# Optimization experiments

Hardware: AMD Instinct MI355X
Metric: run time of the kernel (lower is better)

Reference implementation:

```python
"""Hybrid decoder trunk: 4 interleaved layers alternating two causal token mixers.

Layer i uses mixer (i mod 2): even layers = widened short gated convolution mixer (LFM2 style),
odd layers = widened dilated sliding-window attention (LongNet mixture of dilations) with QK-norm
and a T5 relative-position bias table shared by all attention layers. Each layer is a single
pre-RMSNorm residual sub-layer whose branch carries a Mamba-style SiLU gate path.

Inputs:  x (BATCH, SEQ, D_MODEL) float32 plus per-layer weights (see setup_inputs).
Output:  (BATCH, SEQ, D_MODEL) residual stream after DEPTH layers.
"""
import math
import jax, jax.numpy as jnp
from jax import lax

D_MODEL = 1024
BATCH = 4
SEQ = 4096
DEPTH = 4

N_MIXERS = 2
CONV_EXPAND = 2
CONV_WIDTH = D_MODEL * CONV_EXPAND
CONV_K = 3
HEAD_DIM = 64
HEADS_PER_GROUP = D_MODEL // HEAD_DIM
DILATED_GROUPS = ((128, 1), (512, 4), (2048, 16))
N_GROUPS = len(DILATED_GROUPS)
ATTN_WIDTH = HEADS_PER_GROUP * HEAD_DIM
QKV_COLS = N_GROUPS * 3 * ATTN_WIDTH
BLOCK = 128
N_BUCKETS = 32
MAX_DISTANCE = 2048
EPS = 1e-6
N_CONV_LAYERS = (DEPTH + 1) // 2
N_ATTN_LAYERS = DEPTH // 2


def rms_norm(x, g):
    xf = x.astype(jnp.float32)
    y = xf * lax.rsqrt(jnp.mean(xf * xf, axis=-1, keepdims=True) + EPS)
    return (y * g.astype(jnp.float32)).astype(x.dtype)


def t5_bucket(dist):
    """Causal T5 bucket of a non-negative token distance (int32)."""
    max_exact = N_BUCKETS // 2
    d = jnp.maximum(dist, 1).astype(jnp.float32)
    large = max_exact + (jnp.log(d / max_exact) / math.log(MAX_DISTANCE / max_exact)
                         * (N_BUCKETS - max_exact)).astype(jnp.int32)
    large = jnp.minimum(large, N_BUCKETS - 1)
    return jnp.where(dist < max_exact, dist, large)


def short_conv_mixer(h, w_in, w_conv, w_out):
    """y = W_out( silu(z) * B * conv3(C * u) ), causal depthwise width-3 conv.
    h: (B,S,D); w_in: (D, 4*E); w_conv: (K, E); w_out: (E, D)."""
    S = h.shape[1]
    proj = h @ w_in
    b_gate, c_gate, u, z = jnp.split(proj, 4, axis=-1)
    v = c_gate * u
    vp = jnp.pad(v, ((0, 0), (CONV_K - 1, 0), (0, 0)))
    conv = sum(w_conv[k] * vp[:, k:k + S] for k in range(CONV_K))
    y = b_gate * conv * jax.nn.silu(z)
    return y @ w_out


def dilated_group_attention(q, k, v, bias_tab, window, dilation):
    """Causal dilated sliding-window attention for one head group.
    Query t attends to keys t - dilation*j, j = 0..window/dilation, gathered by stride:
    the sequence is split into `dilation` residue classes, each a dense sub-sequence on which
    the pattern is a causal local window, evaluated with banded 128-query blocks.
    q,k,v: (B,S,H,Dh); bias_tab: (N_BUCKETS, H).
    Returns out (B,S,H,Dh) and log softmax denominator lse (B,S,H) in float32."""
    B, S, H, Dh = q.shape
    L = S // dilation
    nb = -(-L // BLOCK)
    Lp = nb * BLOCK
    span = window // dilation

    def to_sub(t):
        t = t.reshape(B, L, dilation, H, Dh).transpose(0, 2, 3, 1, 4)
        t = jnp.pad(t, ((0, 0), (0, 0), (0, 0), (0, Lp - L), (0, 0)))
        return t.reshape(B, dilation, H, nb, BLOCK, Dh)

    def band(t):
        prev = jnp.pad(t, ((0, 0), (0, 0), (0, 0), (1, 0), (0, 0), (0, 0)))[:, :, :, :-1]
        return jnp.concatenate([prev, t], axis=4)

    qs = to_sub(q)
    kb = band(to_sub(k))
    vb = band(to_sub(v))
    logits = jnp.einsum('brhnqd,brhnkd->brhnqk', qs, kb).astype(jnp.float32) * (HEAD_DIM ** -0.5)

    a = jnp.arange(BLOCK)[:, None]
    kk = jnp.arange(2 * BLOCK)[None, :]
    step = BLOCK + a - kk
    blk = jnp.arange(nb)[:, None, None]
    key_pos = (blk - 1) * BLOCK + kk[None]
    valid = (step >= 0) & (step <= span) & (key_pos >= 0)
    bucket = t5_bucket(jnp.clip(step, 0, span) * dilation)
    bias = bias_tab.astype(jnp.float32)[bucket].transpose(2, 0, 1)[:, None]

    logits = jnp.where(valid, logits + bias, -jnp.inf)
    lse = jax.nn.logsumexp(logits, axis=-1)
    probs = jnp.exp(logits - lse[..., None])
    out = jnp.einsum('brhnqk,brhnkd->brhnqd', probs.astype(v.dtype), vb)

    out = out.reshape(B, dilation, H, Lp, Dh)[:, :, :, :L]
    out = out.transpose(0, 3, 1, 2, 4).reshape(B, S, H, Dh)
    lse = lse.reshape(B, dilation, H, Lp)[:, :, :, :L]
    lse = lse.transpose(0, 3, 1, 2).reshape(B, S, H)
    return out, lse


def dilated_attention_mixer(h, w_in, q_gain, k_gain, w_out, rel_bias):
    """Single combined projection -> 3 dilation groups (q,k,v each) + SiLU gate path.
    Group outputs of the same head slot are merged weighted by their softmax denominators.
    h: (B,S,D); w_in: (D, QKV_COLS + ATTN_WIDTH); q_gain/k_gain: (G, Dh);
    w_out: (ATTN_WIDTH, D); rel_bias: (N_BUCKETS, G*H)."""
    B, S, _ = h.shape
    proj = h @ w_in
    qkv = proj[..., :QKV_COLS].reshape(B, S, N_GROUPS, 3, HEADS_PER_GROUP, HEAD_DIM)
    z = proj[..., QKV_COLS:]
    outs, lses = [], []
    for g, (window, dilation) in enumerate(DILATED_GROUPS):
        q = rms_norm(qkv[:, :, g, 0], q_gain[g])
        k = rms_norm(qkv[:, :, g, 1], k_gain[g])
        bias_g = rel_bias[:, g * HEADS_PER_GROUP:(g + 1) * HEADS_PER_GROUP]
        o, l = dilated_group_attention(q, k, qkv[:, :, g, 2], bias_g, window, dilation)
        outs.append(o)
        lses.append(l)
    alpha = jax.nn.softmax(jnp.stack(lses, axis=0), axis=0)
    o = jnp.sum(alpha[..., None] * jnp.stack(outs, axis=0).astype(jnp.float32), axis=0)
    y = o.reshape(B, S, ATTN_WIDTH).astype(h.dtype) * jax.nn.silu(z)
    return y @ w_out


def setup_inputs(seed: int = 0) -> dict:
    key = jax.random.key(seed)
    ks = jax.random.split(key, 12)
    f32 = jnp.float32
    nc, na = N_CONV_LAYERS, N_ATTN_LAYERS
    x = jax.random.normal(ks[0], (BATCH, SEQ, D_MODEL), f32)
    conv_norm = 1.0 + 0.1 * jax.random.normal(ks[1], (nc, D_MODEL), f32)
    conv_w_in = jax.random.normal(ks[2], (nc, D_MODEL, 4 * CONV_WIDTH), f32) * D_MODEL ** -0.5
    conv_w = jax.random.normal(ks[3], (nc, CONV_K, CONV_WIDTH), f32) * CONV_K ** -0.5
    conv_w_out = jax.random.normal(ks[4], (nc, CONV_WIDTH, D_MODEL), f32) * CONV_WIDTH ** -0.5
    attn_norm = 1.0 + 0.1 * jax.random.normal(ks[5], (na, D_MODEL), f32)
    attn_w_in = jax.random.normal(ks[6], (na, D_MODEL, QKV_COLS + ATTN_WIDTH), f32) * D_MODEL ** -0.5
    attn_q_gain = 1.0 + 0.1 * jax.random.normal(ks[7], (na, N_GROUPS, HEAD_DIM), f32)
    attn_k_gain = 1.0 + 0.1 * jax.random.normal(ks[8], (na, N_GROUPS, HEAD_DIM), f32)
    attn_w_out = jax.random.normal(ks[9], (na, ATTN_WIDTH, D_MODEL), f32) * ATTN_WIDTH ** -0.5
    rel_bias = 0.5 * jax.random.normal(ks[10], (N_BUCKETS, N_GROUPS * HEADS_PER_GROUP), f32)
    return {"x": x, "conv_norm": conv_norm, "conv_w_in": conv_w_in, "conv_w": conv_w,
            "conv_w_out": conv_w_out, "attn_norm": attn_norm, "attn_w_in": attn_w_in,
            "attn_q_gain": attn_q_gain, "attn_k_gain": attn_k_gain, "attn_w_out": attn_w_out,
            "rel_bias": rel_bias}


def reference(x, conv_norm, conv_w_in, conv_w, conv_w_out, attn_norm, attn_w_in,
              attn_q_gain, attn_k_gain, attn_w_out, rel_bias):
    for i in range(DEPTH):
        j = i // N_MIXERS
        if i % N_MIXERS == 0:
            h = rms_norm(x, conv_norm[j])
            x = x + short_conv_mixer(h, conv_w_in[j], conv_w[j], conv_w_out[j])
        else:
            h = rms_norm(x, attn_norm[j])
            x = x + dilated_attention_mixer(h, attn_w_in[j], attn_q_gain[j], attn_k_gain[j],
                                            attn_w_out[j], rel_bias)
    return x
```

## Files before the change

kernel.hip:

```cpp
#include <hip/hip_runtime.h>
#include <cstdio>
#include <cstdint>
#include <cmath>
namespace pg8 {
#define PG8_LAS __attribute__((address_space(3)))
typedef unsigned short bf16_t;
typedef short bf16x8 __attribute__((ext_vector_type(8)));
typedef float f32x4 __attribute__((ext_vector_type(4)));
typedef unsigned u32x4 __attribute__((ext_vector_type(4)));
constexpr int BM = 256, BK = 64, HALF = 128, HTB = HALF * BK * 2  , STAGE_BYTES = 8 * HTB, NXCD = 8, WGM = 8;

__host__ __device__ __forceinline__ int lds_byte(int r, int c) { const int st = (r >> 4) * 2 + (c >> 5), rr = r & 15, cc = c & 31, ob = rr * 64 + cc * 2; return st * 1024 + (ob ^ (((ob >> 9) & 1) << 5)); }
__host__ __device__ __forceinline__ void stage_rc(int b, int& R, int& C) { const int st = b / 1024, sb = b % 1024, swz = sb ^ (((sb >> 9) & 1) << 5); R = (st >> 1) * 16 + swz / 64; C = (st & 1) * 32 + (swz % 64) / 2; }
__host__ __device__ __forceinline__ int perm32(int rho) { const int n = rho >> 4, i = rho & 15; return 8 * (i >> 2) + 4 * n + (i & 3); }

struct Unit { int pm, pn; };
struct Gemm { const bf16_t* A; const bf16_t* Bt; int M, N, K; };

struct StaticOrder {
    int nM, nN, nwg, G, c;
    __host__ __device__ void init(int M, int N, int G_, int c_) { nM = M / BM; nN = N / BM; nwg = nM * nN; G = G_; c = c_; }
    __host__ __device__ bool next(int i, Unit& u) const {
        const long L = (long)i * G + c; if (L >= nwg) return false;
        int wgid = (int)L; { const int q = nwg / NXCD, r = nwg % NXCD, xcd = wgid % NXCD, off = wgid / NXCD; wgid = (xcd < r ? xcd * (q + 1) : r * (q + 1) + (xcd - r) * q) + off; }
// ... 441 lines not shown
                for (int n = 0; n < 2; ++n) {
                    *(f32x4*)(xout + off + bj * 128 + n * 16) = xn[bj][n];
                    v2u w; w.x = pk2(xn[bj][n][0], xn[bj][n][1]); w.y = pk2(xn[bj][n][2], xn[bj][n][3]);
                    *(v2u*)(xb + off + bj * 128 + n * 16) = w;
                }
            ss += __shfl_xor(ss, 16); ss += __shfl_xor(ss, 32);
            if (fq == 0) ssq[(size_t)(u.pm * 256 + ai * 128 + wr * 64 + m * 16 + fr) * 16 + u.pn * 4 + wc] = ss;
        }
    }
};
template <int MODE> struct ResidB {
    static constexpr bool PERM = false, AFTER_DRAIN = false, DUP = false;
    const float* xin; float* xout; bf16_t* xb; float* ssq; bf16_t* xbw;
    template <class Sched> __device__ __forceinline__ void begin(LAS unsigned char*, const Sched&, int) const {}
    __device__ __forceinline__ void operator()(const f32x4 (&acc)[2][2][4][2], const Unit& u, int wr, int wc, int fr, int fq, int) const {
        const int col0 = u.pn * 256 + wc * 32 + 4 * fq;
        const size_t off0 = (size_t)(u.pm * 256 + wr * 64 + fr) * DM + col0;
        if constexpr (MODE == 0) {
            f32x4 pre[4][2][2];
#pragma unroll
            for (int i = 0; i < 4; ++i)
#pragma unroll
                for (int bj = 0; bj < 2; ++bj)
#pragma unroll
                    for (int n = 0; n < 2; ++n) pre[i][bj][n] = *(const f32x4*)(xin + off0 + (size_t)(16 * i) * DM + bj * 128 + n * 16);
#pragma unroll
            for (int i = 0; i < 8; ++i) {
                const int ai = i >> 2, m = i & 3;
                const size_t off = off0 + (size_t)(ai * 128 + m * 16) * DM;
                float ss = 0.f; f32x4 xn[2][2];
#pragma unroll
                for (int bj = 0; bj < 2; ++bj)
#pragma unroll
                    for (int n = 0; n < 2; ++n) { xn[bj][n] = pre[i & 3][bj][n] + acc[ai][bj][m][n]; const f32x4 t = xn[bj][n]; ss += (t[0] * t[0] + t[1] * t[1]) + (t[2] * t[2] + t[3] * t[3]); }
                if (i < 4) {
#pragma unroll
                    for (int bj = 0; bj < 2; ++bj)
#pragma unroll
                        for (int n = 0; n < 2; ++n) pre[i & 3][bj][n] = *(const f32x4*)(xin + off + (size_t)128 * DM + bj * 128 + n * 16);
                }
#pragma unroll
                for (int bj = 0; bj < 2; ++bj)
#pragma unroll
                    for (int n = 0; n < 2; ++n) { v2u w; w.x = pk2(xn[bj][n][0], xn[bj][n][1]); w.y = pk2(xn[bj][n][2], xn[bj][n][3]); *(v2u*)(xbw + off + bj * 128 + n * 16) = w; }
                ss += __shfl_xor(ss, 16); ss += __shfl_xor(ss, 32);
                if (fq == 0) ssq[(size_t)(u.pm * 256 + ai * 128 + wr * 64 + m * 16 + fr) * 16 + u.pn * 4 + wc] = ss;
            }
        } else {
            v2u pre[8][2][2];
#pragma unroll
            for (int i = 0; i < 8; ++i)
#pragma unroll
                for (int bj = 0; bj < 2; ++bj)
#pragma unroll
                    for (int n = 0; n < 2; ++n) pre[i][bj][n] = EP_LD((const v2u*)(xb + off0 + (size_t)((i >> 2) * 128 + (i & 3) * 16) * DM + bj * 128 + n * 16));
#pragma unroll
            for (int i = 0; i < 8; ++i) {
                const int ai = i >> 2, m = i & 3;
                const size_t off = off0 + (size_t)(ai * 128 + m * 16) * DM;
                float ss = 0.f;
#pragma unroll
                for (int bj = 0; bj < 2; ++bj)
#pragma unroll
                    for (int n = 0; n < 2; ++n) {
                        const v2u p = pre[i][bj][n];
                        const f32x4 t = (f32x4){bflo(p.x), bfhi(p.x), bflo(p.y), bfhi(p.y)} + acc[ai][bj][m][n];
                        if constexpr (MODE == 2) { *(f32x4*)(xout + off + bj * 128 + n * 16) = t; }
                        else { ss += (t[0] * t[0] + t[1] * t[1]) + (t[2] * t[2] + t[3] * t[3]); v2u w; w.x = pk2(t[0], t[1]); w.y = pk2(t[2], t[3]); *(v2u*)(xbw + off + bj * 128 + n * 16) = w; }
                    }
                if constexpr (MODE != 2) {
                    ss += __shfl_xor(ss, 16); ss += __shfl_xor(ss, 32);
                    if (fq == 0) ssq[(size_t)(u.pm * 256 + ai * 128 + wr * 64 + m * 16 + fr) * 16 + u.pn * 4 + wc] = ss;
                }
            }
        }
    }
};
struct QKV {
    static constexpr bool PERM = true, AFTER_DRAIN = false, DUP = (DUP_EPI != 0);
    const float* ssq; bf16_t* Q; bf16_t* K; bf16_t* Vv; const float* qg; const float* kg; LAS unsigned char* lds0; int sh; bf16_t* scratch = nullptr; bool probe = false;
    __device__ __forceinline__ void set_probe() { probe = true; }
    template <class Sched> __device__ __forceinline__ void begin(LAS unsigned char* lds, const Sched& S, int tid) const {
        fill_rstab(lds, ssq, S, tid);
        if (tid < 128) ((LAS float*)(lds + GTAB_OFF))[tid] = tid < 64 ? qg[tid] * QSCALE : kg[tid - 64];
    }
    __device__ __forceinline__ void operator()(const f32x4 (&acc)[2][2][4][2], const Unit& u, int wr, int wc, int fr, int fq, int ui) const {
        const int which = u.pn >> 2, h = (u.pn & 3) * 4 + wc;
        bf16_t* base = Q + (ptrdiff_t)(which == 1) * (K - Q) + (ptrdiff_t)(which == 2) * (Vv - Q);
        const LAS float* gp = (const LAS float*)(lds0 + GTAB_OFF) + (which == 1 ? 64 : 0); const float gsc = 1.0f; const bool nrm = which < 2;
        const f32x4 g00 = *(const LAS f32x4*)(gp + 8 * fq), g01 = *(const LAS f32x4*)(gp + 8 * fq + 4), g10 = *(const LAS f32x4*)(gp + 32 + 8 * fq), g11 = *(const LAS f32x4*)(gp + 32 + 8 * fq + 4);
        float rsv[2][4]; tab_rs(lds0, ui, wr, fr, rsv);
#pragma unroll
        for (int ai = 0; ai < 2; ++ai)
#pragma unroll
            for (int m = 0; m < 4; ++m) {
                const int row = u.pm * 256 + ai * 128 + wr * 64 + m * 16 + fr;
                const float rs = rsv[ai][m];
                f32x4 v[2][2]; float ss = 0.f;
#pragma unroll
                for (int bj = 0; bj < 2; ++bj)
#pragma unroll
                    for (int n = 0; n < 2; ++n) { v[bj][n] = acc[ai][bj][m][n] * rs; const f32x4 t = v[bj][n]; ss += (t[0] * t[0] + t[1] * t[1]) + (t[2] * t[2] + t[3] * t[3]); }
                ss += __shfl_xor(ss, 16); ss += __shfl_xor(ss, 32);
                const float rn = gsc * __builtin_amdgcn_rsqf(ss * (1.0f / HD) + EPS);
#pragma unroll
                for (int bj = 0; bj < 2; ++bj) {
                    f32x4 a = v[bj][0], b = v[bj][1];
                    if (nrm) { a = a * (bj == 0 ? g00 : g10) * rn; b = b * (bj == 0 ? g01 : g11) * rn; }
                    v4u w; w.x = pk2(a[0], a[1]); w.y = pk2(a[2], a[3]); w.z = pk2(b[0], b[1]); w.w = pk2(b[2], b[3]);
                    #if DUP_EPI == 2
                    if (probe) st16(scratch + (size_t)blockIdx.x * 65536 + (size_t)(row & 255) * 256 + (h & 3) * 64 + 32 * bj + 8 * fq, w); else
#endif
                    st16(base + hm_row(row, h, sh) + 32 * bj + 8 * fq, w);
                }
            }
    }
};
struct ZMerge {
    static constexpr bool PERM = true, AFTER_DRAIN = false, DUP = false;
    const float* ssq; const bf16_t* O0; const bf16_t* O1; const bf16_t* O2; const float* lse; bf16_t* Y; LAS unsigned char* lds0;
    struct RowIn { v4u a[2], b[2], c[2]; float l0, l1, l2; };
    __device__ __forceinline__ void load_row(RowIn& r, int row, int h, int fq) const {
        const size_t off0 = hm_row(row, h, 0) + 8 * fq, off1 = hm_row(row, h, 2) + 8 * fq, off2 = hm_row(row, h, 4) + 8 * fq;
        r.l0 = lse[((size_t)0 * MROWS + row) * 16 + h]; r.l1 = lse[((size_t)1 * MROWS + row) * 16 + h]; r.l2 = lse[((size_t)2 * MROWS + row) * 16 + h];
#pragma unroll
        for (int bj = 0; bj < 2; ++bj) { r.a[bj] = EP_LD((const v4u*)(O0 + off0 + 32 * bj)); r.b[bj] = EP_LD((const v4u*)(O1 + off1 + 32 * bj)); r.c[bj] = EP_LD((const v4u*)(O2 + off2 + 32 * bj)); }
    }
    template <class Sched> __device__ __forceinline__ void begin(LAS unsigned char* lds, const Sched& S, int tid) const { fill_rstab(lds, ssq, S, tid); }
    __device__ __forceinline__ void operator()(const f32x4 (&acc)[2][2][4][2], const Unit& u, int wr, int wc, int fr, int fq, int ui) const {
        const int h = u.pn * 4 + wc, row0 = u.pm * 256 + wr * 64 + fr;
        RowIn in[4];
        load_row(in[0], row0, h, fq); load_row(in[1], row0 + 16, h, fq);
        float rsv[2][4]; tab_rs(lds0, ui, wr, fr, rsv);
        v4u szp[2][4][2];
#pragma unroll
        for (int ai = 0; ai < 2; ++ai)
#pragma unroll
            for (int m = 0; m < 4; ++m)
#pragma unroll
                for (int bj = 0; bj < 2; ++bj) {
                    const f32x4 z0 = acc[ai][bj][m][0] * rsv[ai][m], z1 = acc[ai][bj][m][1] * rsv[ai][m];
                    float s[8];
#pragma unroll
                    for (int k = 0; k < 4; ++k) { s[k] = z0[k] * sigmoidf_(z0[k]); s[4 + k] = z1[k] * sigmoidf_(z1[k]); }
                    szp[ai][m][bj] = (v4u){pk2(s[0], s[1]), pk2(s[2], s[3]), pk2(s[4], s[5]), pk2(s[6], s[7])};
                }
        load_row(in[2], row0 + 32, h, fq); load_row(in[3], row0 + 48, h, fq);
#pragma unroll
        for (int i = 0; i < 8; ++i) {
            const int ai = i >> 2, m = i & 3, row = row0 + ai * 128 + m * 16;
            const RowIn& r = in[i & 3];
            const float mx = fmaxf(r.l0, fmaxf(r.l1, r.l2));
            float w0 = __builtin_amdgcn_exp2f(r.l0 - mx), w1 = __builtin_amdgcn_exp2f(r.l1 - mx), w2 = __builtin_amdgcn_exp2f(r.l2 - mx);
            const float inv = __builtin_amdgcn_rcpf(w0 + w1 + w2); w0 *= inv; w1 *= inv; w2 *= inv;
#pragma unroll
            for (int bj = 0; bj < 2; ++bj) {
                const v4u a = r.a[bj], b = r.b[bj], c = r.c[bj], sp = szp[ai][m][bj];
                v4u w;
#pragma unroll
                for (int k = 0; k < 4; ++k) {
                    const float ol = w0 * bflo(a[k]) + w1 * bflo(b[k]) + w2 * bflo(c[k]), oh = w0 * bfhi(a[k]) + w1 * bfhi(b[k]) + w2 * bfhi(c[k]);
                    w[k] = pk2(ol * bflo(sp[k]), oh * bfhi(sp[k]));
                }
                st16(Y + (size_t)row * DM + h * HD + 32 * bj + 8 * fq, w);
            }
            if (i + 4 < 8) load_row(in[i & 3], row0 + 128 + m * 16, h, fq);
        }
    }
};
}

#ifndef P0_NT
#define P0_NT 0
#endif
#if P0_NT
#define P0_LD(p) __builtin_nontemporal_load(p)
#else
#define P0_LD(p) (*(p))
#endif
template <int MODE> __device__ __forceinline__ int wt_dest_row(int n) {
    if (MODE == 1) { const int type = n >> 11, e = n & 2047, pn = e >> 6, el = e & 63; return 256 * pn + 128 * (type >> 1) + 32 * (el >> 4) + 16 * (type & 1) + (el & 15); }
    if (MODE == 3) { const int blk = n >> 10, r = n & 1023, h = r >> 6, d = r & 63; return blk * 1024 + 256 * (h >> 2) + 128 * (d >> 5) + 32 * (h & 3) + (d & 31); }
    return n;
}
template <int MODE> __device__ __forceinline__ void p0_transpose_item(const float* W, int K, int N, const float* scale, bf16* WT, LAS float* scr  , int item, int lane) {
    const int nblk = N / 64, kb = item / nblk, nb = item % nblk, k0 = 64 * kb, n0 = 64 * nb;
    const int kr = lane >> 4, c4 = lane & 15;
    f32x4 v[16];
#pragma unroll
    for (int i = 0; i < 16; ++i) v[i] = P0_LD((const GAS f32x4*)(W + (size_t)(k0 + 4 * i + kr) * N + n0 + 4 * c4));
#pragma unroll
    for (int i = 0; i < 16; ++i) { const float s = scale ? scale[k0 + 4 * i + kr] : 1.0f; LAS float* d = scr + (4 * i + kr) * 65 + 4 * c4;
        d[0] = v[i][0] * s; d[1] = v[i][1] * s; d[2] = v[i][2] * s; d[3] = v[i][3] * s; }
    LDS_WAIT(); asm volatile("" ::: "memory");
    const int c = lane & 7, nl = lane >> 3;
#pragma unroll
    for (int j = 0; j < 8; ++j) { const int n = nl + 8 * j; const LAS float* s = scr + (8 * c) * 65 + n;
        v4u o; o.x = pk2(s[0 * 65], s[1 * 65]); o.y = pk2(s[2 * 65], s[3 * 65]); o.z = pk2(s[4 * 65], s[5 * 65]); o.w = pk2(s[6 * 65], s[7 * 65]);
        *(GAS v4u*)(WT + (size_t)wt_dest_row<MODE>(n0 + n) * K + k0 + 8 * c) = o; }
    LDS_WAIT(); asm volatile("" ::: "memory");
}
struct Ptrs {
    const float *x, *conv_norm, *conv_w_in, *conv_w, *conv_w_out, *attn_norm, *attn_w_in, *q_gain, *k_gain, *attn_w_out, *rel_bias;
    float* out; unsigned char* ws;
};
template <int PART> __device__ __forceinline__ void p0_weights(const Ptrs& P, int j, LAS unsigned char* lds, int vcu, int G, int wave, int lane) {
    LAS float* scr = (LAS float*)(lds + wave * 16640);
    const int gw = vcu * 8 + wave, NGW = G * 8;
    bf16* W1 = (bf16*)(P.ws + WS_W1); bf16* W2 = (bf16*)(P.ws + WS_W2); bf16* W3 = (bf16*)(P.ws + WS_W3); bf16* W4 = (bf16*)(P.ws + WS_W4);
    constexpr int I1 = (DM / 64) * (CN / 64), I2 = (CE / 64) * (DM / 64), I3 = (DM / 64) * (AN / 64), I4 = (DM / 64) * (DM / 64);
    if constexpr (PART == 0) {
        for (int it = gw; it < I1; it += NGW) p0_transpose_item<1>(P.conv_w_in + (size_t)j * DM * CN, DM, CN, P.conv_norm + j * DM, W1, scr, it, lane);
    } else {
        for (int it = gw; it < I2 + I3 + I4; it += NGW) {
            int r = it;
            if (r < I2) { p0_transpose_item<0>(P.conv_w_out + (size_t)j * CE * DM, CE, DM, nullptr, W2, scr, r, lane); continue; } r -= I2;
            if (r < I3) { p0_transpose_item<3>(P.attn_w_in + (size_t)j * DM * AN, DM, AN, P.attn_norm + j * DM, W3, scr, r, lane); continue; } r -= I3;
            p0_transpose_item<0>(P.attn_w_out + (size_t)j * DM * DM, DM, DM, nullptr, W4, scr, r, lane);
        }
    }
}
__device__ __forceinline__ void p0_prologue(const Ptrs& P, LAS unsigned char* lds, int vcu, int G, int wave, int lane, int tid) {
    p0_weights<0>(P, 0, lds, vcu, G, wave, lane);
    const int gw = vcu * 8 + wave, NGW = G * 8;
    bf16* XB = (bf16*)(P.ws + WS_XB); float* SSQ = (float*)(P.ws + WS_SSQ);
    for (int m = 2 * gw; m < MROWS; m += 2 * NGW) {
        const GAS f32x4* xr = (const GAS f32x4*)(P.x + (size_t)m * DM) + lane;
        GAS v2u* o8 = (GAS v2u*)(XB + (size_t)m * DM) + lane;
        f32x4 v[8];
#pragma unroll
        for (int jj = 0; jj < 8; ++jj) v[jj] = P0_LD(xr + 64 * jj);
        float s0 = 0.f, s1 = 0.f;
#pragma unroll
        for (int jj = 0; jj < 8; ++jj) { const f32x4 t = v[jj]; const float q = (t.x * t.x + t.y * t.y) + (t.z * t.z + t.w * t.w); if (jj < 4) s0 += q; else s1 += q;
            v2u w; w.x = pk2(t.x, t.y); w.y = pk2(t.z, t.w); o8[64 * jj] = w; }
        s0 = wave_sum(s0); s1 = wave_sum(s1);
        if (lane < 32) SSQ[(size_t)m * 16 + lane] = lane == 0 ? s0 : (lane == 16 ? s1 : 0.f);
    }
    float* BT = (float*)(P.ws + WS_BIAS);
    for (int i = vcu * 512 + tid; i < NG * NH * 132; i += G * 512) {
        const int g = i / (NH * 132), r = i % (NH * 132), h = r / 132, st = r % 132;
        const int dil = g == 0 ? 1 : (g == 1 ? 4 : 16);
        BT[i] = st <= 128 ? P.rel_bias[t5_bucket(st * dil) * (NG * NH) + g * NH + h] * LOG2E : 0.f;
    }
}
__device__ __forceinline__ void conv_fixup(bf16* Y, const float* side, const float* cw, int pm, int tid) {
    if ((pm & 15) == 0) return;
    const int ch = 4 * tid;
    const f32x4 g0 = *(const f32x4*)(side + ((size_t)pm * 6 + 0) * CE + ch), g1 = *(const f32x4*)(side + ((size_t)pm * 6 + 1) * CE + ch);
    const f32x4 c0 = *(const f32x4*)(side + ((size_t)pm * 6 + 2) * CE + ch), c1 = *(const f32x4*)(side + ((size_t)pm * 6 + 3) * CE + ch);
    const f32x4 va = *(const f32x4*)(side + ((size_t)(pm - 1) * 6 + 4) * CE + ch), vb = *(const f32x4*)(side + ((size_t)(pm - 1) * 6 + 5) * CE + ch);
    const f32x4 w0 = *(const f32x4*)(cw + ch), w1 = *(const f32x4*)(cw + CE + ch);
    const f32x4 y0 = g0 * (c0 + w1 * vb + w0 * va), y1 = g1 * (c1 + w0 * vb);
    v2u a, b; a.x = pk2(y0[0], y0[1]); a.y = pk2(y0[2], y0[3]); b.x = pk2(y1[0], y1[1]); b.y = pk2(y1[2], y1[3]);
    *(v2u*)(Y + (size_t)(pm * 256) * CE + ch) = a; *(v2u*)(Y + (size_t)(pm * 256 + 1) * CE + ch) = b;
}

namespace attn {
typedef float f32x16 __attribute__((ext_vector_type(16)));
typedef short s16x4 __attribute__((ext_vector_type(4)));
typedef short v4i16_t __attribute__((ext_vector_type(4)));
constexpr int L_K0 = 0, L_KSZ = 49152, L_V = 98304, L_T = 147456, L_END = 148480, L_WS = 161536 + 256;
__device__ __forceinline__ int crow(int r, int hi) { return (r & 3) + 8 * (r >> 2) + 4 * hi; }
__device__ __forceinline__ s16x4 vtr(LAS const unsigned char* p) { return __builtin_bit_cast(s16x4, __builtin_amdgcn_ds_read_tr16_b64_v4i16((LAS v4i16_t*)p)); }
__device__ __forceinline__ float swapmax(float m) { auto rr = __builtin_amdgcn_permlane32_swap(__float_as_uint(m), __float_as_uint(m), false, false); return fmaxf(__uint_as_float(rr[0]), __uint_as_float(rr[1])); }
__device__ __forceinline__ float swapsum(float m) { auto rr = __builtin_amdgcn_permlane32_swap(__float_as_uint(m), __float_as_uint(m), false, false); return __uint_as_float(rr[0]) + __uint_as_float(rr[1]); }
#define ATT_BAR() asm volatile("s_waitcnt lgkmcnt(0)\n\ts_barrier" ::: "memory")
__device__ __forceinline__ void glds16(const void* gsrc, unsigned lds_dst) { unsigned keep;
    asm volatile("s_mov_b32 %0, m0\n\ts_mov_b32 m0, %2\n\ts_nop 0\n\tglobal_load_lds_dwordx4 %1, off nt\n\ts_mov_b32 m0, %0" : "=&s"(keep) : "v"(gsrc), "s"(lds_dst) : "memory"); }
template <int DIL> struct Job {
    int bh, c, n0, h; size_t rowb, base;
    __device__ __forceinline__ void decode(int id) { constexpr int CPC = (SEQ / DIL) / 256; bh = id >> 4; const int sub = id & 15; c = sub / CPC; n0 = (sub % CPC) * 256; h = bh & 15; rowb = (size_t)(bh >> 4) * SEQ;
        base = ((size_t)bh * SEQ + (size_t)c * (SEQ / DIL)) * HD; }
};
template <int DIL, bool ISV> __device__ __forceinline__ void issue_kv(LAS unsigned char* lds, int dst_off, const bf16* src, const Job<DIL>& J, int w, int lane) {
#pragma unroll
    for (int i = 0; i < 6; ++i) {
        const int kb = w * 6 + i, row = kb * 8 + (lane >> 3), pc = lane & 7;
        int pos = J.n0 - 128 + row; pos = pos < 0 ? 0 : pos;
        const size_t ro = J.base + (size_t)pos * HD;
        const int sw = ISV ? ((((pc >> 2) ^ ((row >> 1) & 1)) * 32) + (pc & 3) * 8) : ((pc ^ ((row >> 1) & 7)) * 8);
        glds16(src + ro + sw, (unsigned)__builtin_amdgcn_readfirstlane((int)((unsigned)(uintptr_t)lds + dst_off + kb * 1024)));
    }
}
__device__ __forceinline__ void ld16_asm(bf16x8& dst, const bf16* p) { asm volatile("global_load_dwordx4 %0, %1, off" : "=v"(dst) : "v"(p) : "memory"); }

template <int DIL> __device__ __forceinline__ void phase(LAS unsigned char* lds, const bf16* QO, bf16* OUT, const bf16* Kg, const bf16* Vg, const float* biasT  , float* lse  , int vcu, int G, int jlo = 0, int jhi = 4) {
    const int tid = threadIdx.x, lane = tid & 63, r32 = lane & 31, hi = lane >> 5;
    const int w = __builtin_amdgcn_readfirstlane(tid >> 6);
    constexpr int NJS = BATCH * NH * 16;
    int id = vcu * 4 + jlo;
    if (id >= NJS || jlo >= jhi) return;
    Job<DIL> J; J.decode(id);
    bf16x8 q0, q1, q2, q3;
    int kcur = L_K0;
    issue_kv<DIL, false>(lds, kcur, Kg, J, w, lane);
    { const bf16* qp = QO + J.base + (size_t)(J.n0 + 32 * w + r32) * HD + hi * 8; ld16_asm(q0, qp); ld16_asm(q1, qp + 16); ld16_asm(q2, qp + 32); ld16_asm(q3, qp + 48); }
    issue_kv<DIL, true>(lds, L_V, Vg, J, w, lane);
    int cur_bh = -1; bool first = true;
    for (;;) {
        const int nid = id + (((id & 3) == jhi - 1) ? (G * 4 - (jhi - 1 - jlo)) : 1);
        const bool has_next = nid < NJS;
        Job<DIL> JN; JN.decode(has_next ? nid : id);
        if (J.bh != cur_bh) {
            cur_bh = J.bh;
            if (tid < 192) { const int step = tid - 32; ((LAS float*)(lds + L_T))[tid] = (step >= 0 && step <= 128) ? biasT[J.h * 132 + step] : -INFINITY; }
        }
        if (first) { first = false; asm volatile("s_waitcnt vmcnt(6)" : "+v"(q0), "+v"(q1), "+v"(q2), "+v"(q3) :: "memory"); }
        ATT_BAR();
        const int knext = kcur ^ L_KSZ;
        bf16x8 n0q, n1q, n2q, n3q;
        if (has_next) {
            issue_kv<DIL, false>(lds, knext, Kg, JN, w, lane);
            const bf16* qp = QO + JN.base + (size_t)(JN.n0 + 32 * w + r32) * HD + hi * 8; ld16_asm(n0q, qp); ld16_asm(n1q, qp + 16); ld16_asm(n2q, qp + 32); ld16_asm(n3q, qp + 48);
        }
        const int n0 = J.n0, h = J.h, c = J.c; const size_t rowb = J.rowb, jbase = J.base;
        const size_t qrow = rowb + (size_t)(n0 + 32 * w + r32) * DIL + c;
        const int jstart = (n0 == 0 && w < 4) ? 4 - w : 0;
        const LAS float* tp = (const LAS float*)(lds + L_T) + (5 + r32 - 4 * hi);
        const LAS unsigned char* kp = lds + kcur + (32 * w + r32) * 128;
        f32x16 S[5];
#pragma unroll
        for (int j = 0; j < 5; ++j) {
            if (j < jstart) {
#pragma unroll
                for (int r = 0; r < 16; ++r) S[j][r] = -INFINITY;
            } else {
                f32x16 cinit;
#pragma unroll
                for (int r = 0; r < 16; ++r) cinit[r] = tp[155 - 32 * j - (r & 3) - 8 * (r >> 2)];
#pragma unroll
                for (int d0 = 0; d0 < 4; ++d0) {
                    const bf16x8 kf = *(const LAS bf16x8*)(kp + 32 * j * 128 + (((2 * d0 + hi) ^ ((r32 >> 1) & 7)) * 16));
                    cinit = __builtin_amdgcn_mfma_f32_32x32x16_bf16(kf, d0 == 0 ? q0 : (d0 == 1 ? q1 : (d0 == 2 ? q2 : q3)), cinit, 0, 0, 0);
                }
                S[j] = cinit;
            }
        }
        float m = -INFINITY;
#pragma unroll
        for (int j = 0; j < 5; ++j)
#pragma unroll
            for (int r = 0; r < 16; ++r) m = fmaxf(m, S[j][r]);
        m = swapmax(m);
        float lsum = 0.f;
#pragma unroll
        for (int j = 0; j < 5; ++j)
#pragma unroll
            for (int r = 0; r < 16; ++r) { const float p = __builtin_amdgcn_exp2f(S[j][r] - m); S[j][r] = p; lsum += p; }
        lsum = swapsum(lsum);
        if (has_next) asm volatile("s_waitcnt vmcnt(10)" ::: "memory"); else asm volatile("s_waitcnt vmcnt(0)" ::: "memory");
        ATT_BAR();
        f32x16 o[2];
#pragma unroll
        for (int r = 0; r < 16; ++r) { o[0][r] = 0.f; o[1][r] = 0.f; }
        const int vq = (lane & 15) >> 2, vx = (vq >> 1) & 1;
        const LAS unsigned char* vrow = lds + L_V + (32 * w + 4 * hi + vq) * 128 + ((lane >> 4) & 1) * 32 + (lane & 3) * 8;
        const LAS unsigned char* vbh[2] = {vrow + vx * 64, vrow + (1 - vx) * 64};
#pragma unroll
        for (int j = 0; j < 5; ++j)
#pragma unroll
            for (int s = 0; s < 2; ++s) {
                v4u pw; pw.x = pk2(S[j][8 * s], S[j][8 * s + 1]); pw.y = pk2(S[j][8 * s + 2], S[j][8 * s + 3]); pw.z = pk2(S[j][8 * s + 4], S[j][8 * s + 5]); pw.w = pk2(S[j][8 * s + 6], S[j][8 * s + 7]);
                const bf16x8 pa = __builtin_bit_cast(bf16x8, pw);
#pragma unroll
                for (int d0 = 0; d0 < 2; ++d0) {
                    const s16x4 lo = vtr(vbh[d0] + (32 * j + 16 * s) * 128), hh = vtr(vbh[d0] + (32 * j + 16 * s + 8) * 128);
                    const bf16x8 vf = (bf16x8){lo[0], lo[1], lo[2], lo[3], hh[0], hh[1], hh[2], hh[3]};
                    o[d0] = __builtin_amdgcn_mfma_f32_32x32x16_bf16(pa, vf, o[d0], 0, 0, 0);
                }
            }
        ATT_BAR();
        if (has_next) issue_kv<DIL, true>(lds, L_V, Vg, JN, w, lane);
        LAS float* wsf = (LAS float*)(lds + L_WS) + w * 64;
        if (hi == 0) { wsf[r32] = lsum; lse[qrow * 16 + h] = m + log2f(lsum); }
        asm volatile("s_waitcnt lgkmcnt(0)" ::: "memory");
        float rli[16];
#pragma unroll
        for (int r = 0; r < 16; ++r) rli[r] = __builtin_amdgcn_rcpf(wsf[crow(r, hi)]);
        LAS bf16* stg = (LAS bf16*)(lds + kcur) + w * 2048;
#pragma unroll
        for (int r = 0; r < 16; ++r) { const int orow = crow(r, hi);
#pragma unroll
            for (int d0 = 0; d0 < 2; ++d0) stg[orow * 64 + d0 * 32 + r32] = (bf16)(pk2(o[d0][r] * rli[r], 0.f) & 0xffffu); }
        asm volatile("s_waitcnt lgkmcnt(0)" ::: "memory");
#pragma unroll
        for (int i = 0; i < 4; ++i) { const int row = i * 8 + (lane >> 3), ch = lane & 7; const v4u v = *(const LAS v4u*)(stg + row * 64 + ch * 8);
            st16(OUT + jbase + (size_t)(n0 + 32 * w + row) * HD + ch * 8, v); }
        if (!has_next) break;
        asm volatile("s_waitcnt vmcnt(6)" : "+v"(n0q), "+v"(n1q), "+v"(n2q), "+v"(n3q) :: "memory");
        id = nid; J = JN; q0 = n0q; q1 = n1q; q2 = n2q; q3 = n3q; kcur = knext;
    }
    asm volatile("s_waitcnt vmcnt(0) lgkmcnt(0)\n\ts_barrier" ::: "memory");
}
#undef ATT_BAR
}

#ifndef PARITY_SPLIT
#define PARITY_SPLIT 1
#endif
#ifndef GEMM_SP2
#define GEMM_SP2 true
#endif
#ifndef GEMM_ALIGN
#define GEMM_ALIGN true
#endif
#ifndef DUP_RES
#define DUP_RES 0
#endif
#ifndef DUP_A2
#define DUP_A2 0
#endif
#ifndef DUP_A3
#define DUP_A3 0
#endif
#ifndef ATT_SPLIT
#define ATT_SPLIT 4
#endif
#ifndef DUP_EPI
#define DUP_EPI 0
#endif
#ifndef PARITY_EXPR
#define PARITY_EXPR ((bx & 1) != 0)
#endif
#ifndef ONE_ALIGN
#define ONE_ALIGN false
#endif
#ifndef DUP_BAR
#define DUP_BAR 0
#endif
constexpr int LDS_BYTES = 163840;
constexpr int XCH_OFF = 131072;
constexpr int MISC_OFF = 161536;
struct Args { const float* in[11]; float* out; unsigned char* ws; int ph_lo, ph_hi; };

enum PhaseKind { PK_P0A, PK_P0B, PK_C1, PK_C3, PK_A1, PK_A1A2, PK_A2, PK_A3, PK_A4 };
struct PhaseDesc { int kind, j, g; };
__host__ __device__ constexpr PhaseDesc phase_desc(int ph) {
    if (ph == 0) return {PK_P0A, 0, 0};
    const int j = ph >= 9 ? 1 : 0, s = ph - (j ? 9 : 1);
    switch (s) {
        case 0: return {PK_C1, j, 0};
        case 1: return {PK_C3, j, 0};
        case 2: return {PK_A1, j, 0};
        case 3: return {PK_A1A2, j, 0};
        case 4: return {PK_A1A2, j, 1};
        case 5: return {PK_A2, j, 2};
        case 6: return {PK_A3, j, 0};
        default: return {PK_A4, j, 0};
    }
}
__device__ __forceinline__ size_t kbuf_off(int g) { return g == 1 ? WS_KB : WS_KA; }
__device__ __forceinline__ size_t vbuf_off(int g) { return g == 1 ? WS_VB : WS_VA; }

template <int J, int G1> __device__ __forceinline__ void run_qkv_gemm(const Args& args, LAS unsigned char* lds, int G, int bx) {
    unsigned char* ws = args.ws;
    bf16* XB = (bf16*)(ws + WS_XB); float* SSQ = (float*)(ws + WS_SSQ);
    bf16* QO = (bf16*)(ws + WS_QO) + (size_t)G1 * MROWS * DM;
    pg8::Gemm gm{XB, (const bf16*)(ws + WS_W3) + (size_t)G1 * 3072 * DM, MROWS, 3072, DM}; pg8::StaticOrder S; S.init(MROWS, 3072, G, bx);
    epi::QKV E{SSQ, QO, (bf16*)(ws + kbuf_off(G1)), (bf16*)(ws + vbuf_off(G1)), args.in[7] + (J * NG + G1) * HD, args.in[8] + (J * NG + G1) * HD, lds, 2 * G1, (DUP_EPI != 0 && G1 == 0) ? (bf16*)(ws + WS_QO) + (size_t)2 * MROWS * DM : nullptr};
    pg8::gemm_phase<epi::QKV, pg8::StaticOrder, GEMM_ALIGN, GEMM_SP2>(lds, gm, S, E);
}
template <int G0> __device__ __forceinline__ void run_attn(const Args& args, LAS unsigned char* lds, int vcu, int G, int jlo = 0, int jhi = 4) {
    unsigned char* ws = args.ws;
    constexpr int dil = G0 == 0 ? 1 : (G0 == 1 ? 4 : 16);
    bf16* QO = (bf16*)(ws + WS_QO) + (size_t)G0 * MROWS * DM;
    attn::phase<dil>(lds, QO, QO, (const bf16*)(ws + kbuf_off(G0)), (const bf16*)(ws + vbuf_off(G0)), (const float*)(ws + WS_BIAS) + G0 * NH * 132, (float*)(ws + WS_LSE) + (size_t)G0 * MROWS * 16, vcu, G, jlo, jhi);
}

template <int PH> __device__ __forceinline__ void run_phase(const Args& args, LAS unsigned char* lds) {
    constexpr PhaseDesc D = phase_desc(PH);
    constexpr int j = D.j;
    const int tid = threadIdx.x, lane = tid & 63, wave = __builtin_amdgcn_readfirstlane(tid >> 6);
    const int G = gridDim.x, bx = blockIdx.x, vcu = (G % 8 == 0) ? (bx % 8) * (G / 8) + bx / 8 : bx;
// ... 104 lines not shown
```

Before: 1.544 ms.

## Restructure dilated-attention pipeline: double-buffer V, interleave softmax exp with PV MFMAs

```diff
diff --git a/kernel.hip b/kernel.hip
--- a/kernel.hip
+++ b/kernel.hip
@@ -547,12 +547,12 @@
     __device__ __forceinline__ void set_probe() { probe = true; }
     template <class Sched> __device__ __forceinline__ void begin(LAS unsigned char* lds, const Sched& S, int tid) const {
         fill_rstab(lds, ssq, S, tid);
-        if (tid < 128) ((LAS float*)(lds + GTAB_OFF))[tid] = tid < 64 ? qg[tid] * QSCALE : kg[tid - 64];
+        if (tid < 64) ((LAS float*)(lds + GTAB_OFF))[tid] = qg[tid] * kg[tid] * QSCALE;
     }
     __device__ __forceinline__ void operator()(const f32x4 (&acc)[2][2][4][2], const Unit& u, int wr, int wc, int fr, int fq, int ui) const {
         const int which = u.pn >> 2, h = (u.pn & 3) * 4 + wc;
         bf16_t* base = Q + (ptrdiff_t)(which == 1) * (K - Q) + (ptrdiff_t)(which == 2) * (Vv - Q);
-        const LAS float* gp = (const LAS float*)(lds0 + GTAB_OFF) + (which == 1 ? 64 : 0); const float gsc = 1.0f; const bool nrm = which < 2;
+        const LAS float* gp = (const LAS float*)(lds0 + GTAB_OFF);
         const f32x4 g00 = *(const LAS f32x4*)(gp + 8 * fq), g01 = *(const LAS f32x4*)(gp + 8 * fq + 4), g10 = *(const LAS f32x4*)(gp + 32 + 8 * fq), g11 = *(const LAS f32x4*)(gp + 32 + 8 * fq + 4);
         float rsv[2][4]; tab_rs(lds0, ui, wr, fr, rsv);
 #pragma unroll
@@ -561,21 +561,19 @@
             for (int m = 0; m < 4; ++m) {
                 const int row = u.pm * 256 + ai * 128 + wr * 64 + m * 16 + fr;
                 const float rs = rsv[ai][m];
-                f32x4 v[2][2]; float ss = 0.f;
-#pragma unroll
-                for (int bj = 0; bj < 2; ++bj)
-#pragma unroll
-                    for (int n = 0; n < 2; ++n) { v[bj][n] = acc[ai][bj][m][n] * rs; const f32x4 t = v[bj][n]; ss += (t[0] * t[0] + t[1] * t[1]) + (t[2] * t[2] + t[3] * t[3]); }
-                ss += __shfl_xor(ss, 16); ss += __shfl_xor(ss, 32);
-                const float rn = gsc * __builtin_amdgcn_rsqf(ss * (1.0f / HD) + EPS);
+                float sc = rs;
+                if (which < 2) {
+                    f32x4 sq = acc[ai][0][m][0] * acc[ai][0][m][0];
+                    sq = __builtin_elementwise_fma(acc[ai][0][m][1], acc[ai][0][m][1], sq); sq = __builtin_elementwise_fma(acc[ai][1][m][0], acc[ai][1][m][0], sq); sq = __builtin_elementwise_fma(acc[ai][1][m][1], acc[ai][1][m][1], sq);
+                    float ss = (sq[0] + sq[1]) + (sq[2] + sq[3]);
+                    ss += __shfl_xor(ss, 16); ss += __shfl_xor(ss, 32);
+                    sc = rs * __builtin_amdgcn_rsqf(ss * (rs * rs * (1.0f / HD)) + EPS);
+                }
 #pragma unroll
                 for (int bj = 0; bj < 2; ++bj) {
-                    f32x4 a = v[bj][0], b = v[bj][1];
-                    if (nrm) { a = a * (bj == 0 ? g00 : g10) * rn; b = b * (bj == 0 ? g01 : g11) * rn; }
+                    f32x4 a = acc[ai][bj][m][0] * sc, b = acc[ai][bj][m][1] * sc;
+                    if (which == 0) { a = a * (bj == 0 ? g00 : g10); b = b * (bj == 0 ? g01 : g11); }
                     v4u w; w.x = pk2(a[0], a[1]); w.y = pk2(a[2], a[3]); w.z = pk2(b[0], b[1]); w.w = pk2(b[2], b[3]);
-                    #if DUP_EPI == 2
-                    if (probe) st16(scratch + (size_t)blockIdx.x * 65536 + (size_t)(row & 255) * 256 + (h & 3) * 64 + 32 * bj + 8 * fq, w); else
-#endif
                     st16(base + hm_row(row, h, sh) + 32 * bj + 8 * fq, w);
                 }
             }
@@ -725,27 +723,30 @@
 typedef float f32x16 __attribute__((ext_vector_type(16)));
 typedef short s16x4 __attribute__((ext_vector_type(4)));
 typedef short v4i16_t __attribute__((ext_vector_type(4)));
-constexpr int L_K0 = 0, L_KSZ = 49152, L_V = 98304, L_T = 147456, L_END = 148480, L_WS = 161536 + 256;
+constexpr int L_K = 0, L_V0 = 49152, L_VSZ = 49152, L_T = 147456, L_END = 148480;
 __device__ __forceinline__ int crow(int r, int hi) { return (r & 3) + 8 * (r >> 2) + 4 * hi; }
 __device__ __forceinline__ s16x4 vtr(LAS const unsigned char* p) { return __builtin_bit_cast(s16x4, __builtin_amdgcn_ds_read_tr16_b64_v4i16((LAS v4i16_t*)p)); }
 __device__ __forceinline__ float swapmax(float m) { auto rr = __builtin_amdgcn_permlane32_swap(__float_as_uint(m), __float_as_uint(m), false, false); return fmaxf(__uint_as_float(rr[0]), __uint_as_float(rr[1])); }
 __device__ __forceinline__ float swapsum(float m) { auto rr = __builtin_amdgcn_permlane32_swap(__float_as_uint(m), __float_as_uint(m), false, false); return __uint_as_float(rr[0]) + __uint_as_float(rr[1]); }
 #define ATT_BAR() asm volatile("s_waitcnt lgkmcnt(0)\n\ts_barrier" ::: "memory")
-__device__ __forceinline__ void glds16(const void* gsrc, unsigned lds_dst) { unsigned keep;
-    asm volatile("s_mov_b32 %0, m0\n\ts_mov_b32 m0, %2\n\ts_nop 0\n\tglobal_load_lds_dwordx4 %1, off nt\n\ts_mov_b32 m0, %0" : "=&s"(keep) : "v"(gsrc), "s"(lds_dst) : "memory"); }
 template <int DIL> struct Job {
     int bh, c, n0, h; size_t rowb, base;
     __device__ __forceinline__ void decode(int id) { constexpr int CPC = (SEQ / DIL) / 256; bh = id >> 4; const int sub = id & 15; c = sub / CPC; n0 = (sub % CPC) * 256; h = bh & 15; rowb = (size_t)(bh >> 4) * SEQ;
         base = ((size_t)bh * SEQ + (size_t)c * (SEQ / DIL)) * HD; }
 };
+__device__ __forceinline__ void glds16s(unsigned voff, const void* sbase, unsigned lds_dst) { unsigned keep;
+    asm volatile("s_mov_b32 %0, m0\n\ts_mov_b32 m0, %2\n\ts_nop 0\n\tglobal_load_lds_dwordx4 %1, %3 nt\n\ts_mov_b32 m0, %0" : "=&s"(keep) : "v"(voff), "s"(lds_dst), "s"(sbase) : "memory"); }
 template <int DIL, bool ISV> __device__ __forceinline__ void issue_kv(LAS unsigned char* lds, int dst_off, const bf16* src, const Job<DIL>& J, int w, int lane) {
+    const int r8 = lane >> 3, pc = lane & 7;
+    const bf16* sbase = src + J.base;
+    const int pos0 = J.n0 - 128 + w * 48 + r8;
+    const int swE = ISV ? ((((pc >> 2) ^ ((r8 >> 1) & 1)) * 64) + (pc & 3) * 16) : ((pc ^ (r8 >> 1)) * 16);
+    const int swO = ISV ? swE : ((pc ^ (4 + (r8 >> 1))) * 16);
 #pragma unroll
     for (int i = 0; i < 6; ++i) {
-        const int kb = w * 6 + i, row = kb * 8 + (lane >> 3), pc = lane & 7;
-        int pos = J.n0 - 128 + row; pos = pos < 0 ? 0 : pos;
-        const size_t ro = J.base + (size_t)pos * HD;
-        const int sw = ISV ? ((((pc >> 2) ^ ((row >> 1) & 1)) * 32) + (pc & 3) * 8) : ((pc ^ ((row >> 1) & 7)) * 8);
-        glds16(src + ro + sw, (unsigned)__builtin_amdgcn_readfirstlane((int)((unsigned)(uintptr_t)lds + dst_off + kb * 1024)));
+        int pos = pos0 + 8 * i; pos = pos < 0 ? 0 : pos;
+        const unsigned voff = (unsigned)(pos * 128 + ((i & 1) ? swO : swE));
+        glds16s(voff, sbase, (unsigned)__builtin_amdgcn_readfirstlane((int)((unsigned)(uintptr_t)lds + dst_off + (w * 6 + i) * 1024)));
     }
 }
 __device__ __forceinline__ void ld16_asm(bf16x8& dst, const bf16* p) { asm volatile("global_load_dwordx4 %0, %1, off" : "=v"(dst) : "v"(p) : "memory"); }
@@ -758,32 +759,27 @@
     if (id >= NJS || jlo >= jhi) return;
     Job<DIL> J; J.decode(id);
     bf16x8 q0, q1, q2, q3;
-    int kcur = L_K0;
-    issue_kv<DIL, false>(lds, kcur, Kg, J, w, lane);
+    int vcur = L_V0;
+    issue_kv<DIL, false>(lds, L_K, Kg, J, w, lane);
     { const bf16* qp = QO + J.base + (size_t)(J.n0 + 32 * w + r32) * HD + hi * 8; ld16_asm(q0, qp); ld16_asm(q1, qp + 16); ld16_asm(q2, qp + 32); ld16_asm(q3, qp + 48); }
-    issue_kv<DIL, true>(lds, L_V, Vg, J, w, lane);
-    int cur_bh = -1; bool first = true;
+    issue_kv<DIL, true>(lds, vcur, Vg, J, w, lane);
+    asm volatile("s_waitcnt vmcnt(0)" : "+v"(q0), "+v"(q1), "+v"(q2), "+v"(q3) :: "memory");
+    int cur_bh = -1;
     for (;;) {
         const int nid = id + (((id & 3) == jhi - 1) ? (G * 4 - (jhi - 1 - jlo)) : 1);
         const bool has_next = nid < NJS;
-        Job<DIL> JN; JN.decode(has_next ? nid : id);
         if (J.bh != cur_bh) {
             cur_bh = J.bh;
             if (tid < 192) { const int step = tid - 32; ((LAS float*)(lds + L_T))[tid] = (step >= 0 && step <= 128) ? biasT[J.h * 132 + step] : -INFINITY; }
         }
-        if (first) { first = false; asm volatile("s_waitcnt vmcnt(6)" : "+v"(q0), "+v"(q1), "+v"(q2), "+v"(q3) :: "memory"); }
         ATT_BAR();
-        const int knext = kcur ^ L_KSZ;
-        bf16x8 n0q, n1q, n2q, n3q;
-        if (has_next) {
-            issue_kv<DIL, false>(lds, knext, Kg, JN, w, lane);
-            const bf16* qp = QO + JN.base + (size_t)(JN.n0 + 32 * w + r32) * HD + hi * 8; ld16_asm(n0q, qp); ld16_asm(n1q, qp + 16); ld16_asm(n2q, qp + 32); ld16_asm(n3q, qp + 48);
-        }
+        const int vnext = vcur == L_V0 ? L_V0 + L_VSZ : L_V0;
+        if (has_next) { Job<DIL> JN; JN.decode(nid); issue_kv<DIL, true>(lds, vnext, Vg, JN, w, lane); }
         const int n0 = J.n0, h = J.h, c = J.c; const size_t rowb = J.rowb, jbase = J.base;
         const size_t qrow = rowb + (size_t)(n0 + 32 * w + r32) * DIL + c;
         const int jstart = (n0 == 0 && w < 4) ? 4 - w : 0;
         const LAS float* tp = (const LAS float*)(lds + L_T) + (5 + r32 - 4 * hi);
-        const LAS unsigned char* kp = lds + kcur + (32 * w + r32) * 128;
+        const LAS unsigned char* kp = lds + L_K + (32 * w + r32) * 128;
         f32x16 S[5];
 #pragma unroll
         for (int j = 0; j < 5; ++j) {
@@ -808,53 +804,59 @@
 #pragma unroll
             for (int r = 0; r < 16; ++r) m = fmaxf(m, S[j][r]);
         m = swapmax(m);
+        ATT_BAR();
+        bf16x8 n0q, n1q, n2q, n3q;
+        if (has_next) {
+            Job<DIL> JN; JN.decode(nid);
+            issue_kv<DIL, false>(lds, L_K, Kg, JN, w, lane);
+            const bf16* qp = QO + JN.base + (size_t)(JN.n0 + 32 * w + r32) * HD + hi * 8; ld16_asm(n0q, qp); ld16_asm(n1q, qp + 16); ld16_asm(n2q, qp + 32); ld16_asm(n3q, qp + 48);
+        }
+        f32x16 o0, o1;
+        const int vq = (lane & 15) >> 2, vx = (vq >> 1) & 1;
+        const LAS unsigned char* vrow = lds + vcur + (32 * w + 4 * hi + vq) * 128 + ((lane >> 4) & 1) * 32 + (lane & 3) * 8;
+        const LAS unsigned char* vb0 = vrow + vx * 64; const LAS unsigned char* vb1 = vrow + (1 - vx) * 64;
         float lsum = 0.f;
-#pragma unroll
-        for (int j = 0; j < 5; ++j)
-#pragma unroll
-            for (int r = 0; r < 16; ++r) { const float p = __builtin_amdgcn_exp2f(S[j][r] - m); S[j][r] = p; lsum += p; }
+#define ATT_EXPQ(J_, Q_) do { _Pragma("unroll") for (int r_ = 4 * (Q_); r_ < 4 * (Q_) + 4; ++r_) { const float p_ = __builtin_amdgcn_exp2f(S[J_][r_] - m); S[J_][r_] = p_; lsum += p_; } } while (0)
+        ATT_EXPQ(0, 0); ATT_EXPQ(0, 1); ATT_EXPQ(0, 2); ATT_EXPQ(0, 3);
+#pragma unroll
+        for (int j = 0; j < 5; ++j) {
+            v4u pw0, pw1;
+            pw0.x = pk2(S[j][0], S[j][1]); pw0.y = pk2(S[j][2], S[j][3]); pw0.z = pk2(S[j][4], S[j][5]); pw0.w = pk2(S[j][6], S[j][7]);
+            pw1.x = pk2(S[j][8], S[j][9]); pw1.y = pk2(S[j][10], S[j][11]); pw1.z = pk2(S[j][12], S[j][13]); pw1.w = pk2(S[j][14], S[j][15]);
+            const bf16x8 pa0 = __builtin_bit_cast(bf16x8, pw0), pa1 = __builtin_bit_cast(bf16x8, pw1);
+#pragma unroll
+            for (int q4 = 0; q4 < 4; ++q4) {
+                const int s = q4 >> 1, d0 = q4 & 1;
+                const LAS unsigned char* vb = d0 == 0 ? vb0 : vb1;
+                const s16x4 lo = vtr(vb + (32 * j + 16 * s) * 128), hh = vtr(vb + (32 * j + 16 * s + 8) * 128);
+                const bf16x8 vf = (bf16x8){lo[0], lo[1], lo[2], lo[3], hh[0], hh[1], hh[2], hh[3]};
+                const f32x16 zz = (f32x16){0.f, 0.f, 0.f, 0.f, 0.f, 0.f, 0.f, 0.f, 0.f, 0.f, 0.f, 0.f, 0.f, 0.f, 0.f, 0.f};
+                if (d0 == 0) o0 = __builtin_amdgcn_mfma_f32_32x32x16_bf16(vf, s == 0 ? pa0 : pa1, (j == 0 && s == 0) ? zz : o0, 0, 0, 0);
+                else         o1 = __builtin_amdgcn_mfma_f32_32x32x16_bf16(vf, s == 0 ? pa0 : pa1, (j == 0 && s == 0) ? zz : o1, 0, 0, 0);
+                if (j < 4) ATT_EXPQ((j < 4 ? j + 1 : 4), q4);
+            }
+        }
+#undef ATT_EXPQ
         lsum = swapsum(lsum);
-        if (has_next) asm volatile("s_waitcnt vmcnt(10)" ::: "memory"); else asm volatile("s_waitcnt vmcnt(0)" ::: "memory");
         ATT_BAR();
-        f32x16 o[2];
-#pragma unroll
-        for (int r = 0; r < 16; ++r) { o[0][r] = 0.f; o[1][r] = 0.f; }
-        const int vq = (lane & 15) >> 2, vx = (vq >> 1) & 1;
-        const LAS unsigned char* vrow = lds + L_V + (32 * w + 4 * hi + vq) * 128 + ((lane >> 4) & 1) * 32 + (lane & 3) * 8;
-        const LAS unsigned char* vbh[2] = {vrow + vx * 64, vrow + (1 - vx) * 64};
-#pragma unroll
-        for (int j = 0; j < 5; ++j)
-#pragma unroll
-            for (int s = 0; s < 2; ++s) {
-                v4u pw; pw.x = pk2(S[j][8 * s], S[j][8 * s + 1]); pw.y = pk2(S[j][8 * s + 2], S[j][8 * s + 3]); pw.z = pk2(S[j][8 * s + 4], S[j][8 * s + 5]); pw.w = pk2(S[j][8 * s + 6], S[j][8 * s + 7]);
-                const bf16x8 pa = __builtin_bit_cast(bf16x8, pw);
-#pragma unroll
-                for (int d0 = 0; d0 < 2; ++d0) {
-                    const s16x4 lo = vtr(vbh[d0] + (32 * j + 16 * s) * 128), hh = vtr(vbh[d0] + (32 * j + 16 * s + 8) * 128);
-                    const bf16x8 vf = (bf16x8){lo[0], lo[1], lo[2], lo[3], hh[0], hh[1], hh[2], hh[3]};
-                    o[d0] = __builtin_amdgcn_mfma_f32_32x32x16_bf16(pa, vf, o[d0], 0, 0, 0);
-                }
-            }
-        ATT_BAR();
-        if (has_next) issue_kv<DIL, true>(lds, L_V, Vg, JN, w, lane);
-        LAS float* wsf = (LAS float*)(lds + L_WS) + w * 64;
-        if (hi == 0) { wsf[r32] = lsum; lse[qrow * 16 + h] = m + log2f(lsum); }
+        const float inv = __builtin_amdgcn_rcpf(lsum);
+        LAS unsigned char* stg = lds + vcur + w * 4096;
+#pragma unroll
+        for (int d0 = 0; d0 < 2; ++d0)
+#pragma unroll
+            for (int g4 = 0; g4 < 4; ++g4) {
+                const f32x16 od = d0 == 0 ? o0 : o1;
+                v2u pk; pk.x = pk2(od[4 * g4] * inv, od[4 * g4 + 1] * inv); pk.y = pk2(od[4 * g4 + 2] * inv, od[4 * g4 + 3] * inv);
+                *(LAS v2u*)(stg + r32 * 128 + (((4 * d0 + g4) ^ (r32 & 7)) * 16) + hi * 8) = pk;
+            }
         asm volatile("s_waitcnt lgkmcnt(0)" ::: "memory");
-        float rli[16];
-#pragma unroll
-        for (int r = 0; r < 16; ++r) rli[r] = __builtin_amdgcn_rcpf(wsf[crow(r, hi)]);
-        LAS bf16* stg = (LAS bf16*)(lds + kcur) + w * 2048;
-#pragma unroll
-        for (int r = 0; r < 16; ++r) { const int orow = crow(r, hi);
-#pragma unroll
-            for (int d0 = 0; d0 < 2; ++d0) stg[orow * 64 + d0 * 32 + r32] = (bf16)(pk2(o[d0][r] * rli[r], 0.f) & 0xffffu); }
-        asm volatile("s_waitcnt lgkmcnt(0)" ::: "memory");
-#pragma unroll
-        for (int i = 0; i < 4; ++i) { const int row = i * 8 + (lane >> 3), ch = lane & 7; const v4u v = *(const LAS v4u*)(stg + row * 64 + ch * 8);
+        if (has_next) asm volatile("s_waitcnt vmcnt(0)" : "+v"(n0q), "+v"(n1q), "+v"(n2q), "+v"(n3q) :: "memory");
+#pragma unroll
+        for (int i = 0; i < 4; ++i) { const int row = i * 8 + (lane >> 3), ch = lane & 7; const v4u v = *(const LAS v4u*)(stg + row * 128 + ((ch ^ (row & 7)) * 16));
             st16(OUT + jbase + (size_t)(n0 + 32 * w + row) * HD + ch * 8, v); }
+        if (hi == 0) lse[qrow * 16 + h] = m + log2f(lsum);
         if (!has_next) break;
-        asm volatile("s_waitcnt vmcnt(6)" : "+v"(n0q), "+v"(n1q), "+v"(n2q), "+v"(n3q) :: "memory");
-        id = nid; J = JN; q0 = n0q; q1 = n1q; q2 = n2q; q3 = n3q; kcur = knext;
+        id = nid; J.decode(nid); q0 = n0q; q1 = n1q; q2 = n2q; q3 = n3q; vcur = vnext;
     }
     asm volatile("s_waitcnt vmcnt(0) lgkmcnt(0)\n\ts_barrier" ::: "memory");
 }
```

New measurement: 1.535 ms. Within noise of the previous version (-0.5%).
